# Optimization experiments

Hardware: AMD Instinct MI355X
Metric: run time of the kernel (lower is better)

Reference implementation:

```python
import math
import jax, jax.numpy as jnp
from jax import lax


D_MODEL = 1024
BATCH = 4
SEQ = 8192
DEPTH = 2

A_HEADS = 4
A_HEAD_DIM = 64
A_V_DIM = 2 * A_HEAD_DIM
A_WIDTH = A_HEADS * A_V_DIM
A_COLS = 3 * A_WIDTH
R_HEAD = 64
R_WIDTH = D_MODEL - A_WIDTH
R_HEADS = R_WIDTH // R_HEAD
N_DIR = 2
DECAY_LORA = 64
ICL_LORA = 64
GATE_LORA = 128
R_COLS = 3 * R_WIDTH + N_DIR * (DECAY_LORA + ICL_LORA) + GATE_LORA
R_SPLITS = (R_WIDTH, 2 * R_WIDTH, 3 * R_WIDTH,
            3 * R_WIDTH + N_DIR * DECAY_LORA,
            3 * R_WIDTH + N_DIR * (DECAY_LORA + ICL_LORA))
IN_COLS = A_COLS + R_COLS
D_FF = 4 * D_MODEL
ROPE_THETA = 10000.0
Q_BLOCK = 128
NORM_EPS = 1e-6
SUBLN_EPS = 1e-5
GN_EPS = 64e-5
N_MOD = 6


def rmsnorm(x, g, eps=NORM_EPS):
    x32 = x.astype(jnp.float32)
    y = x32 * lax.rsqrt(jnp.mean(x32 * x32, axis=-1, keepdims=True) + eps)
    return (y * g.astype(jnp.float32)).astype(x.dtype)


def rope_tables(seq, dim):
    inv = 1.0 / (ROPE_THETA ** (jnp.arange(0, dim, 2, dtype=jnp.float32) / dim))
    ang = jnp.arange(seq, dtype=jnp.float32)[:, None] * inv[None, :]
    return jnp.cos(ang), jnp.sin(ang)


def apply_rope(t, cos, sin):
    t32 = t.astype(jnp.float32)
    half = t.shape[-1] // 2
    t1, t2 = t32[..., :half], t32[..., half:]
    c = cos[None, :, None, None, :]
    s = sin[None, :, None, None, :]
    return jnp.concatenate([t1 * c - t2 * s, t1 * s + t2 * c], axis=-1).astype(t.dtype)


def diff_attention(zq, zk, zv, lam_q1, lam_k1, lam_q2, lam_k2, subln_w, lam_init):
    f32 = jnp.float32
    B, S, _ = zq.shape
    q = zq.reshape(B, S, A_HEADS, 2, A_HEAD_DIM)
    k = zk.reshape(B, S, A_HEADS, 2, A_HEAD_DIM)
    v = zv.reshape(B, S, A_HEADS, A_V_DIM)
    cos, sin = rope_tables(S, A_HEAD_DIM)
    q = apply_rope(q, cos, sin)
    k = apply_rope(k, cos, sin)
    lam = (jnp.exp(jnp.sum(lam_q1.astype(f32) * lam_k1.astype(f32)))
           - jnp.exp(jnp.sum(lam_q2.astype(f32) * lam_k2.astype(f32))) + lam_init)
    n_blocks = S // Q_BLOCK
    qb = q.reshape(B, n_blocks, Q_BLOCK, A_HEADS, 2, A_HEAD_DIM).swapaxes(0, 1)
    scale = A_HEAD_DIM ** -0.5

    def block(q_blk):
        s = jnp.einsum('bqhcd,bkhcd->bhcqk', q_blk, k).astype(f32) * scale
        p = jax.nn.softmax(s, axis=-1)
        w = p[:, :, 0] - lam * p[:, :, 1]
        return jnp.einsum('bhqk,bkhe->bqhe', w.astype(v.dtype), v)

    o = lax.map(block, qb)
    o = o.swapaxes(0, 1).reshape(B, S, A_HEADS, A_V_DIM).astype(f32)
    o = o * lax.rsqrt(jnp.mean(o * o, axis=-1, keepdims=True) + SUBLN_EPS)
    o = o * subln_w.astype(f32) * (1.0 - lam_init)
    return o.reshape(B, S, A_WIDTH).astype(zq.dtype)


def centred_shift_mix(z, mu):
    zp = jnp.pad(z, ((0, 0), (1, 1), (0, 0)))
    nb = 0.5 * (zp[:, :-2] + zp[:, 2:])
    return z + mu.astype(z.dtype) * (nb - z)


def rwkv7_step(state, inp):
    r_t, w_t, k_t, v_t, kk_t, a_t = inp
    sa = jnp.einsum('dbhvk,dbhk->dbhv', state, kk_t)
    state = (state * w_t[..., None, :]
             - sa[..., :, None] * (kk_t * a_t)[..., None, :]
             + v_t[..., :, None] * k_t[..., None, :])
    y = jnp.einsum('dbhvk,dbhk->dbhv', state, r_t)
    return state, y


def rwkv7_bidirectional(z, mu, w0, w2, a0, a2, g2, k_k, k_a, r_k, lnx_w, lnx_b):
    f32 = jnp.float32
    B, S, _ = z.shape
    z = centred_shift_mix(z, mu)
    r, k, v, zd, za, zg = jnp.split(z.astype(f32), R_SPLITS, axis=-1)
    zd = zd.reshape(B, S, N_DIR, DECAY_LORA)
    za = za.reshape(B, S, N_DIR, ICL_LORA)
    wl = w0.astype(f32) + jnp.einsum('bsdr,drc->bsdc', jnp.tanh(zd), w2.astype(f32))
    wl = -jax.nn.softplus(-wl) - 0.5
    decay = jnp.exp(-jnp.exp(wl))
    a = jax.nn.sigmoid(a0.astype(f32) + jnp.einsum('bsdr,drc->bsdc', za, a2.astype(f32)))
    g = jnp.einsum('bsr,rc->bsc', jax.nn.sigmoid(zg), g2.astype(f32))
    heads = lambda t: t.reshape(t.shape[:-1] + (R_HEADS, R_HEAD))
    kk = heads(k * k_k.astype(f32))
    kk = kk / jnp.maximum(jnp.sqrt(jnp.sum(kk * kk, axis=-1, keepdims=True)), 1e-12)
    kd = k[:, :, None, :] * (1.0 + (a - 1.0) * k_a.astype(f32))
    rh, vh = heads(r), heads(v)
    decay_h, a_h, kd_h = heads(decay), heads(a), heads(kd)

    def dir_shared(t):
        return jnp.stack([t, jnp.flip(t, 1)], 0).transpose(2, 0, 1, 3, 4)

    def dir_own(t):
        return jnp.stack([t[:, :, 0], jnp.flip(t[:, :, 1], 1)], 0).transpose(2, 0, 1, 3, 4)

    xs = (dir_shared(rh), dir_own(decay_h), dir_own(kd_h),
          dir_shared(vh), dir_shared(kk), dir_own(a_h))
    state0 = jnp.zeros((N_DIR, B, R_HEADS, R_HEAD, R_HEAD), f32)
    _, ys = lax.scan(rwkv7_step, state0, xs)
    y = (ys[:, 0] + jnp.flip(ys[:, 1], 0)).transpose(1, 0, 2, 3)
    mean = jnp.mean(y, axis=-1, keepdims=True)
    var = jnp.mean(jnp.square(y - mean), axis=-1, keepdims=True)
    y = ((y - mean) * lax.rsqrt(var + GN_EPS)).reshape(B, S, R_WIDTH)
    y = y * lnx_w.astype(f32) + lnx_b.astype(f32)
    bonus = jnp.sum(rh[:, :, None] * kd_h * r_k.astype(f32), axis=-1, keepdims=True) * vh[:, :, None]
    y = y + jnp.sum(bonus, axis=2).reshape(B, S, R_WIDTH)
    return (y * g).astype(z.dtype)


def setup_inputs(seed: int = 0) -> dict:
    key = jax.random.key(seed)
    ks = iter(jax.random.split(key, 32))
    L, D, f32 = DEPTH, D_MODEL, jnp.float32

    def nrm(shape, scale):
        return jax.random.normal(next(ks), shape, f32) * scale

    x = nrm((BATCH, SEQ, D), 1.0)
    c = nrm((BATCH, D), 1.0)
    w_ada = nrm((L, D, N_MOD * D), 0.5 * D ** -0.5)
    b_ada = nrm((L, N_MOD * D), 0.02)
    norm1 = 1.0 + nrm((L, D), 0.02)
    norm2 = 1.0 + nrm((L, D), 0.02)
    w_in = nrm((L, D, IN_COLS), D ** -0.5)
    w_out = nrm((L, D, D), D ** -0.5)
    lam_q1 = nrm((L, A_HEAD_DIM), 0.1)
    lam_k1 = nrm((L, A_HEAD_DIM), 0.1)
    lam_q2 = nrm((L, A_HEAD_DIM), 0.1)
    lam_k2 = nrm((L, A_HEAD_DIM), 0.1)
    subln_w = 1.0 + nrm((L, A_V_DIM), 0.02)
    tshift_mu = jax.random.uniform(next(ks), (L, R_COLS), f32)
    ramp = (jnp.arange(R_WIDTH, dtype=f32) / (R_WIDTH - 1)) ** 0.9
    decay_w0 = (-6.0 + 5.0 * ramp + 0.5)[None, None, :] + nrm((L, N_DIR, R_WIDTH), 0.3)
    decay_w2 = nrm((L, N_DIR, DECAY_LORA, R_WIDTH), 0.5 * DECAY_LORA ** -0.5)
    icl_a0 = nrm((L, N_DIR, R_WIDTH), 0.3)
    icl_a2 = nrm((L, N_DIR, ICL_LORA, R_WIDTH), ICL_LORA ** -0.5)
    gate_g2 = nrm((L, GATE_LORA, R_WIDTH), GATE_LORA ** -0.5)
    k_k = 0.85 + nrm((L, R_WIDTH), 0.05)
    k_a = 1.0 + nrm((L, R_WIDTH), 0.05)
    r_k = nrm((L, R_HEADS, R_HEAD), 0.1)
    lnx_w = 1.0 + nrm((L, R_WIDTH), 0.02)
    lnx_b = nrm((L, R_WIDTH), 0.02)
    w_up = nrm((L, D, D_FF), D ** -0.5)
    w_down = nrm((L, D_FF, D), D_FF ** -0.5)
    norm_f = 1.0 + nrm((D,), 0.02)
    return {'x': x, 'c': c, 'w_ada': w_ada, 'b_ada': b_ada, 'norm1': norm1, 'norm2': norm2,
            'w_in': w_in, 'w_out': w_out, 'lam_q1': lam_q1, 'lam_k1': lam_k1,
            'lam_q2': lam_q2, 'lam_k2': lam_k2, 'subln_w': subln_w, 'tshift_mu': tshift_mu,
            'decay_w0': decay_w0, 'decay_w2': decay_w2, 'icl_a0': icl_a0, 'icl_a2': icl_a2,
            'gate_g2': gate_g2, 'k_k': k_k, 'k_a': k_a, 'r_k': r_k, 'lnx_w': lnx_w,
            'lnx_b': lnx_b, 'w_up': w_up, 'w_down': w_down, 'norm_f': norm_f}


def reference(x, c, w_ada, b_ada, norm1, norm2, w_in, w_out, lam_q1, lam_k1, lam_q2, lam_k2,
              subln_w, tshift_mu, decay_w0, decay_w2, icl_a0, icl_a2, gate_g2, k_k, k_a, r_k,
              lnx_w, lnx_b, w_up, w_down, norm_f):
    for l in range(DEPTH):
        lam_init = 0.8 - 0.6 * math.exp(-0.3 * l)
        mod = jax.nn.silu(c) @ w_ada[l] + b_ada[l]
        sh1, sc1, gt1, sh2, sc2, gt2 = [m[:, None, :] for m in jnp.split(mod, N_MOD, axis=-1)]
        h = rmsnorm(x, norm1[l]) * (1.0 + sc1) + sh1
        proj = jnp.einsum('bsd,dc->bsc', h, w_in[l])
        zq = proj[..., :A_WIDTH]
        zk = proj[..., A_WIDTH:2 * A_WIDTH]
        zv = proj[..., 2 * A_WIDTH:A_COLS]
        zr = proj[..., A_COLS:]
        att = diff_attention(zq, zk, zv, lam_q1[l], lam_k1[l], lam_q2[l], lam_k2[l],
                             subln_w[l], lam_init)
        rec = rwkv7_bidirectional(zr, tshift_mu[l], decay_w0[l], decay_w2[l], icl_a0[l],
                                  icl_a2[l], gate_g2[l], k_k[l], k_a[l], r_k[l],
                                  lnx_w[l], lnx_b[l])
        mix = jnp.einsum('bsd,de->bse', jnp.concatenate([att, rec], axis=-1), w_out[l])
        x = x + gt1 * mix
        h = rmsnorm(x, norm2[l]) * (1.0 + sc2) + sh2
        u = jnp.square(jax.nn.relu(jnp.einsum('bsd,df->bsf', h, w_up[l])))
        x = x + gt2 * jnp.einsum('bsf,fd->bsd', u, w_down[l])
    return rmsnorm(x, norm_f)
```

## Files before the change

kernel.hip:

```cpp
#include <hip/hip_runtime.h>
#include <hip/hip_bf16.h>
#include <hip/hip_cooperative_groups.h>
#include <cstdio>
#include <cmath>
namespace cg = cooperative_groups;

#define DEVI __device__ __forceinline__
using bf16 = __hip_bfloat16;
typedef short bf16x8 __attribute__((ext_vector_type(8)));
typedef short s16x4 __attribute__((ext_vector_type(4)));
typedef float f32x16 __attribute__((ext_vector_type(16)));
typedef float f32x4 __attribute__((ext_vector_type(4)));
typedef unsigned u32x4 __attribute__((ext_vector_type(4)));
typedef unsigned u32x2 __attribute__((ext_vector_type(2)));
typedef float f32x2 __attribute__((ext_vector_type(2)));

constexpr int NTOK = 32768, SEQ = 8192, DM = 1024, LDP = 3456, DFF = 4096;
constexpr int NTHR = 512;
constexpr size_t MiB = 1024 * 1024;
constexpr size_t OFF_WT_IN = 0;
constexpr size_t OFF_WT_OUT = OFF_WT_IN + (size_t)3456 * 1024 * 2;
constexpr size_t OFF_WT_UP = OFF_WT_OUT + (size_t)1024 * 1024 * 2;
constexpr size_t OFF_WT_DOWN = OFF_WT_UP + (size_t)4096 * 1024 * 2;
constexpr size_t OFF_W2T = OFF_WT_DOWN + (size_t)4096 * 1024 * 2;
// ... 16 lines not shown
  const float *x, *c, *w_ada, *b_ada, *norm1, *norm2, *w_in, *w_out, *lam_q1, *lam_k1, *lam_q2, *lam_k2, *subln_w, *tshift_mu,
      *decay_w0, *decay_w2, *icl_a0, *icl_a2, *gate_g2, *k_k, *k_a, *r_k, *lnx_w, *lnx_b, *w_up, *w_down, *norm_f;
  float* out;
  char* ws;
  float inv_freq[32];
};

DEVI void grid_barrier(unsigned* bar, unsigned& target) {
  asm volatile("s_waitcnt vmcnt(0) lgkmcnt(0)" ::: "memory");
  __syncthreads();
  target += gridDim.x;
  if (threadIdx.x == 0) {
    __builtin_amdgcn_fence(__ATOMIC_RELEASE, "agent");
    asm volatile("s_waitcnt vmcnt(0)" ::: "memory");
    __hip_atomic_fetch_add(bar, 1u, __ATOMIC_RELAXED, __HIP_MEMORY_SCOPE_AGENT);
    while (__hip_atomic_load(bar, __ATOMIC_RELAXED, __HIP_MEMORY_SCOPE_AGENT) < target) __builtin_amdgcn_s_sleep(2);
    __builtin_amdgcn_fence(__ATOMIC_ACQUIRE, "agent");
    asm volatile("s_waitcnt vmcnt(0)" ::: "memory");
  }
  __syncthreads();
}
#define GSYNC() grid_barrier(gbar, gtarget)
struct Params;
#define GAS __attribute__((address_space(1)))
template <class T> DEVI T* launder(T* q) { unsigned long long u = (unsigned long long)q; asm volatile("" : "+v"(u)); return (T*)(GAS T*)u; }
DEVI char* ws_launder(char* w) { return launder(w); }
#define WSV(p) ws_launder((p).ws)
DEVI int tid_opaque() { int t = threadIdx.x; asm volatile("" : "+v"(t)); return t; }
DEVI int crow(int r, int hi) { return (r & 3) + 8 * (r >> 2) + 4 * hi; }
DEVI unsigned cvtpk(float lo, float hi) {
  unsigned r; asm volatile("v_cvt_pk_bf16_f32 %0, %1, %2" : "=v"(r) : "v"(lo), "v"(hi)); return r;
}
DEVI unsigned short f2bf(float x) { return (unsigned short)(cvtpk(x, 0.f) & 0xffffu); }
DEVI float bf2f(unsigned short u) { return __uint_as_float(((unsigned)u) << 16); }
DEVI float bflo(unsigned u) { return __uint_as_float(u << 16); }
DEVI float bfhi(unsigned u) { return __uint_as_float(u & 0xffff0000u); }
template <int CTRL> DEVI float dppf(float x) {
  return __builtin_bit_cast(float, __builtin_amdgcn_mov_dpp(__builtin_bit_cast(int, x), CTRL, 0xf, 0xf, true));
}
DEVI float red8(float x) { x += dppf<0xB1>(x); x += dppf<0x4E>(x); x += dppf<0x141>(x); return x; }
DEVI float red16(float x) { x = red8(x); x += dppf<0x128>(x); return x; }
DEVI float red64(float x) { x = red16(x); x += __shfl_xor(x, 16); x += __shfl_xor(x, 32); return x; }
DEVI float sigmoidf_(float x) { return 1.f / (1.f + __expf(-x)); }
DEVI void unpack8(u32x4 v, float* f) {
  f[0] = bflo(v[0]); f[1] = bfhi(v[0]); f[2] = bflo(v[1]); f[3] = bfhi(v[1]);
  f[4] = bflo(v[2]); f[5] = bfhi(v[2]); f[6] = bflo(v[3]); f[7] = bfhi(v[3]);
}
// ... 103 lines not shown
#pragma unroll
    for (int j = 0; j < 4; ++j) { v[j] = *(const f32x4*)&x[(size_t)row * DM + j * 256 + lane * 4]; ss += v[j][0] * v[j][0] + v[j][1] * v[j][1] + v[j][2] * v[j][2] + v[j][3] * v[j][3]; }
    ss = red64(ss);
    const float rstd = rsqrtf(ss * (1.f / 1024.f) + 1e-6f);
#pragma unroll
    for (int j = 0; j < 4; ++j) {
      const int col = j * 256 + lane * 4;
      const f32x4 g4 = *(const f32x4*)&g[col];
      f32x4 o = {v[j][0] * rstd * g4[0], v[j][1] * rstd * g4[1], v[j][2] * rstd * g4[2], v[j][3] * rstd * g4[3]};
#ifdef SANITIZE
      for (int e = 0; e < 4; ++e) if (!(fabsf(o[e]) < 1e30f)) o[e] = 0.f;
#endif
      *(f32x4*)&x[(size_t)row * DM + col] = o;
    }
  }
}

template <class Epi>
DEVI void gemm_tile(const bf16* __restrict__ A, int lda, const bf16* __restrict__ Bt, int ldb, int K, int m0, int n0, char* lds, Epi&& epi) {
  const int tid = tid_opaque(), wid = tid >> 6, lane = tid & 63, r32 = lane & 31, hi = lane >> 5;
  const int wm = wid >> 1, wn = wid & 1;
  char* As = lds; char* Bs = lds + 65536;
  f32x16 acc00 = {}, acc01 = {}, acc02 = {}, acc03 = {}, acc10 = {}, acc11 = {}, acc12 = {}, acc13 = {};
  const int lrow = tid >> 3, lch = tid & 7;
  const bf16* Ag = A + (size_t)(m0 + lrow) * lda + lch * 8;
  const bf16* Bg = Bt + (size_t)(n0 + lrow) * ldb + lch * 8;
  const int wsw = lrow * 128 + ((lch ^ ((lrow >> 1) & 7)) * 16);
  bf16x8 ra0, ra1, ra2, ra3, rb0, rb1, rb2, rb3;
#define GLOAD(k0) do { ra0 = *(const bf16x8*)(Ag + (k0)); ra1 = *(const bf16x8*)(Ag + (size_t)64 * lda + (k0)); \
    ra2 = *(const bf16x8*)(Ag + (size_t)128 * lda + (k0)); ra3 = *(const bf16x8*)(Ag + (size_t)192 * lda + (k0)); \
    rb0 = *(const bf16x8*)(Bg + (k0)); rb1 = *(const bf16x8*)(Bg + (size_t)64 * ldb + (k0)); \
    rb2 = *(const bf16x8*)(Bg + (size_t)128 * ldb + (k0)); rb3 = *(const bf16x8*)(Bg + (size_t)192 * ldb + (k0)); } while (0)
#define LWRITE(buf) do { char* a_ = As + (buf) * 32768 + wsw; char* b_ = Bs + (buf) * 32768 + wsw; \
    *(bf16x8*)(a_) = ra0; *(bf16x8*)(a_ + 64 * 128) = ra1; *(bf16x8*)(a_ + 128 * 128) = ra2; *(bf16x8*)(a_ + 192 * 128) = ra3; \
    *(bf16x8*)(b_) = rb0; *(bf16x8*)(b_ + 64 * 128) = rb1; *(bf16x8*)(b_ + 128 * 128) = rb2; *(bf16x8*)(b_ + 192 * 128) = rb3; } while (0)
  const int KT = K >> 6;
  const int arow0 = wm * 64 + r32, arow1 = arow0 + 32, brow0 = wn * 128 + r32;
  const int asw = (arow0 >> 1) & 7;
  const int bsw = (brow0 >> 1) & 7;
  GLOAD(0); LWRITE(0); __syncthreads();
#pragma unroll 2
  for (int kt = 0; kt < KT; ++kt) {
    if (kt + 1 < KT) GLOAD((kt + 1) * 64);
    const char* Ab = As + (kt & 1) * 32768; const char* Bb = Bs + (kt & 1) * 32768;
#pragma unroll
    for (int kk = 0; kk < 4; ++kk) {
      const int ch = kk * 2 + hi;
      const bf16x8 a0 = *(const bf16x8*)(Ab + arow0 * 128 + ((ch ^ asw) * 16));
      const bf16x8 a1 = *(const bf16x8*)(Ab + arow1 * 128 + ((ch ^ asw) * 16));
      const bf16x8 b0 = *(const bf16x8*)(Bb + brow0 * 128 + ((ch ^ bsw) * 16));
      const bf16x8 b1 = *(const bf16x8*)(Bb + (brow0 + 32) * 128 + ((ch ^ bsw) * 16));
      const bf16x8 b2 = *(const bf16x8*)(Bb + (brow0 + 64) * 128 + ((ch ^ bsw) * 16));
      const bf16x8 b3 = *(const bf16x8*)(Bb + (brow0 + 96) * 128 + ((ch ^ bsw) * 16));
      acc00 = __builtin_amdgcn_mfma_f32_32x32x16_bf16(b0, a0, acc00, 0, 0, 0);
      acc01 = __builtin_amdgcn_mfma_f32_32x32x16_bf16(b1, a0, acc01, 0, 0, 0);
      acc02 = __builtin_amdgcn_mfma_f32_32x32x16_bf16(b2, a0, acc02, 0, 0, 0);
      acc03 = __builtin_amdgcn_mfma_f32_32x32x16_bf16(b3, a0, acc03, 0, 0, 0);
      acc10 = __builtin_amdgcn_mfma_f32_32x32x16_bf16(b0, a1, acc10, 0, 0, 0);
      acc11 = __builtin_amdgcn_mfma_f32_32x32x16_bf16(b1, a1, acc11, 0, 0, 0);
      acc12 = __builtin_amdgcn_mfma_f32_32x32x16_bf16(b2, a1, acc12, 0, 0, 0);
      acc13 = __builtin_amdgcn_mfma_f32_32x32x16_bf16(b3, a1, acc13, 0, 0, 0);
    }
    if (kt + 1 < KT) LWRITE((kt + 1) & 1);
    __syncthreads();
  }
#undef GLOAD
#undef LWRITE
  const int mw = m0 + wm * 64 + r32, nw = n0 + wn * 128;
  epi(acc00, acc01, acc02, acc03, mw, nw, hi);
  epi(acc10, acc11, acc12, acc13, mw + 32, nw, hi);
}
DEVI u32x2 pk4(float a, float b, float c, float d) { u32x2 r = {cvtpk(a, b), cvtpk(c, d)}; return r; }

constexpr float ATT_SCALE = 0.125f;
constexpr float ATT_THR = 8.f;
constexpr int SHM_V = 64 * 128 * 2, SHM_K = 64 * 128 * 2;
#define KSWZ(row, colB) ((row) * 256 + ((colB) ^ (((row) & 7) << 4)))
#define SBAR() __builtin_amdgcn_sched_barrier(0)
DEVI void partialSM(f32x16& p0, f32x16& p1, float& m_reg, float& mn, float& alpha) {
  constexpr float C = ATT_SCALE * 1.4426950408889634f;
  float pmax = p0[0];
#pragma unroll
  for (int r = 1; r < 16; ++r) pmax = fmaxf(pmax, p0[r]);
#pragma unroll
  for (int r = 0; r < 16; ++r) pmax = fmaxf(pmax, p1[r]);
  { auto rr = __builtin_amdgcn_permlane32_swap(__float_as_uint(pmax), __float_as_uint(pmax), false, false);
    pmax = fmaxf(__uint_as_float(rr[0]), __uint_as_float(rr[1])); }
  if (__builtin_expect(__all(pmax - m_reg <= ATT_THR / ATT_SCALE), 1)) { mn = m_reg; alpha = 1.f; }
  else { mn = fmaxf(m_reg, pmax); alpha = __builtin_amdgcn_exp2f((m_reg - mn) * C); m_reg = mn; }
  const float mnC = -mn * C;
#pragma unroll
  for (int r = 0; r < 16; ++r) p0[r] = __builtin_amdgcn_exp2f(fmaf(p0[r], C, mnC));
#pragma unroll
  for (int r = 0; r < 16; ++r) p1[r] = __builtin_amdgcn_exp2f(fmaf(p1[r], C, mnC));
}
DEVI void finishSM(f32x16& p0, f32x16& p1, float alpha, float& l_reg, bf16x8& pa0, bf16x8& pa1, bf16x8& pa2, bf16x8& pa3) {
  float ps = 0;
#pragma unroll
  for (int r = 0; r < 16; ++r) ps += p0[r];
#pragma unroll
  for (int r = 0; r < 16; ++r) ps += p1[r];
// ... 34 lines not shown
  char* V_lds = lds; char* K_lds = lds + 2 * SHM_V;
  float* wsl = (float*)(lds + 2 * SHM_V + 2 * SHM_K) + wid * 64; float* li_l = wsl; float* al_l = wsl + 32;
  const size_t rowQ = (size_t)b * SEQ + (size_t)qb * 128 + wq * 32;
  const bf16* Kh = PJ + (size_t)b * SEQ * LDP + 512 + h * 128;
  float m1 = -1e30f, l1 = 0; f32x16 o1[4] = {}; bf16x8 qr[4];
  { const bf16* Qw = PJ + (rowQ + r32) * LDP + h * 128 + cmp * 64 + hi * 8;
#pragma unroll
    for (int d0 = 0; d0 < 4; ++d0) qr[d0] = *(const bf16x8*)(Qw + d0 * 16); }
  const int sr = tid >> 4, sc = (tid & 15) * 8, vst0 = v_st(sr, sc), vst1 = v_st(32 + sr, sc);
  const int vb0 = (int)(uintptr_t)V_lds + v_rd_base(lane);
  int kof0[4], kof1[4];
#pragma unroll
  for (int d0 = 0; d0 < 4; ++d0) { const int cb = ((cmp * 4 + d0) * 16 + hi * 8) * 2; kof0[d0] = KSWZ(r32, cb); kof1[d0] = KSWZ(32 + r32, cb); }
  bf16x8 vs0, vs1, ks0, ks1;
  const bf16* kpA = Kh + (size_t)sr * LDP + sc; const bf16* kpB = kpA + (size_t)32 * LDP;
  kpA = launder(kpA); kpB = launder(kpB);
#define SLOAD() do { vs0 = *(const bf16x8*)(kpA + 512); vs1 = *(const bf16x8*)(kpB + 512); ks0 = *(const bf16x8*)(kpA); ks1 = *(const bf16x8*)(kpB); \
    kpA += (size_t)64 * LDP; kpB += (size_t)64 * LDP; } while (0)
#define SWRITE(bb) do { *(bf16x8*)(V_lds + (bb) * SHM_V + vst0) = vs0; *(bf16x8*)(V_lds + (bb) * SHM_V + vst1) = vs1; const int kc = sc * 2; \
    *(bf16x8*)(K_lds + (bb) * SHM_K + KSWZ(sr, kc)) = ks0; *(bf16x8*)(K_lds + (bb) * SHM_K + KSWZ(32 + sr, kc)) = ks1; } while (0)
#define RESC(a, o) do { if (__any((a) < 1.f)) { if (hi == 0) al_l[r32] = (a); asm volatile("s_waitcnt lgkmcnt(0)" ::: "memory"); \
    _Pragma("unroll") for (int d = 0; d < 4; ++d) _Pragma("unroll") for (int r = 0; r < 16; ++r) o[d][r] *= al_l[crow(r, hi)]; } } while (0)
  constexpr int NT = SEQ / 64;
  SLOAD(); SWRITE(0); __syncthreads();
  for (int j = 0; j < NT; ++j) {
    if (j + 1 < NT) SLOAD();
    const char* Kb = K_lds + (j & 1) * SHM_K; const int vb = vb0 + (j & 1) * SHM_V;
    f32x16 p0 = {}, p1 = {}; float mn, al; bf16x8 pa0, pa1, pa2, pa3;
#pragma unroll
    for (int d0 = 0; d0 < 4; ++d0) {
      const bf16x8 b0 = *reinterpret_cast<const bf16x8*>(Kb + kof0[d0]);
      const bf16x8 b1 = *reinterpret_cast<const bf16x8*>(Kb + kof1[d0]);
      p0 = __builtin_amdgcn_mfma_f32_32x32x16_bf16(b0, qr[d0], p0, 0, 0, 0);
      p1 = __builtin_amdgcn_mfma_f32_32x32x16_bf16(b1, qr[d0], p1, 0, 0, 0);
    }
    partialSM(p0, p1, m1, mn, al);
    RESC(al, o1);
    finishSM(p0, p1, al, l1, pa0, pa1, pa2, pa3); SBAR();
    pv_d0(o1, vb, pa0, pa1, pa2, pa3);
    if (j + 1 < NT) SWRITE((j + 1) & 1);
    __syncthreads();
  }
#undef SLOAD
#undef SWRITE
#undef RESC
  if (hi == 0) li_l[r32] = (cmp ? lam : 1.f) / l1;
  asm volatile("s_waitcnt lgkmcnt(0)" ::: "memory");
#pragma unroll
  for (int r = 0; r < 16; ++r) { const float c1 = li_l[crow(r, hi)];
#pragma unroll
    for (int d = 0; d < 4; ++d) o1[d][r] *= c1; }
  float* X = (float*)lds + wq * 4096 + lane;
  if (cmp == 1) {
#pragma unroll
    for (int d = 0; d < 4; ++d)
#pragma unroll
      for (int r = 0; r < 16; ++r) X[(d * 16 + r) * 64] = o1[d][r];
  }
  __syncthreads();
  if (cmp == 0 && do_store) {
    float sw[4];
#pragma unroll
    for (int d = 0; d < 4; ++d) sw[d] = subw[d * 32 + r32] * one_m_li;
    bf16* Ow = PJ + (rowQ + 4 * hi) * LDP + h * 128 + r32;
#pragma unroll
// ... 49 lines not shown
}

constexpr int SC_T = 16;
constexpr int SC_DIR = 5 * SC_T * 64 + SC_T * 8;
constexpr int SC_BUF = 2 * SC_DIR;
constexpr int SC_SY = 2 * SC_BUF;
struct ScRaw { u32x2 c0, c1, c2, au, om; };
#define SC_BAR() asm volatile("s_waitcnt lgkmcnt(0)\n\ts_barrier" ::: "memory")
template <int MODE>
DEVI void phase_scan(const Params& p, int l, char* lds) {
  const bf16* PJ = (const bf16*)(WSV(p) + OFF_U);
  const bf16* Aa = (const bf16*)(WSV(p) + OFF_A);
  const _Float16* OM = (const _Float16*)(WSV(p) + OFF_OMW);
  _Float16* YH = (_Float16*)(WSV(p) + OFF_H);
  const bf16* VV = (const bf16*)(WSV(p) + OFF_ZL);
  float* L = (float*)lds;
  const int tid = tid_opaque(), wid = tid >> 6, lane = tid & 63, l16 = lane & 15;
  const bool producer = wid >= 4;
  const int stid = tid & 255;
  const int wdir = (wid >> 1) & 1, rowl = (wid & 1) * 4 + (lane >> 4);
  const int si = stid >> 4, sn = (stid & 15) * 4;
  constexpr int NCH = SEQ / SC_T;
  for (int it = blockIdx.x; it < 256; it += gridDim.x) {
    const int q8 = it & 7, h = (it >> 3) & 7, b = it >> 6;
    const int cbase = h * 64 + sn;
    float kk4[4], ka4[4];
#pragma unroll
    for (int j = 0; j < 4; ++j) { kk4[j] = p.k_k[l * 512 + cbase + j]; ka4[j] = p.k_a[l * 512 + cbase + j]; }
    f32x2 Sa = {0.f, 0.f}, Sb = {0.f, 0.f};
    ScRaw xa0, xb0, xa1, xb1;
#define SC_LOAD(chk_, d_, RW) do { const int s = (chk_) * SC_T + si; const int pos = (d_) ? (SEQ - 1 - s) : s; const size_t R = (size_t)b * SEQ + pos; \
      const bf16* base = PJ + R * LDP + 512 + cbase; \
      RW.c0 = *(const u32x2*)(base); RW.c1 = *(const u32x2*)(base + 512); RW.c2 = *(const u32x2*)(VV + R * 512 + cbase); \
      RW.au = *(const u32x2*)&Aa[(R * 2 + (d_)) * 512 + cbase]; RW.om = *(const u32x2*)&OM[(R * 2 + (d_)) * 512 + cbase]; } while (0)
#define SC_PROC(buf_, d_, RW) do { float* sd = L + (buf_) * SC_BUF + (d_) * SC_DIR; \
      const float rc[4] = {bflo(RW.c0[0]), bfhi(RW.c0[0]), bflo(RW.c0[1]), bfhi(RW.c0[1])}; \
      const float kc[4] = {bflo(RW.c1[0]), bfhi(RW.c1[0]), bflo(RW.c1[1]), bfhi(RW.c1[1])}; \
      const float a4[4] = {bflo(RW.au[0]), bfhi(RW.au[0]), bflo(RW.au[1]), bfhi(RW.au[1])}; \
      typedef _Float16 h4 __attribute__((ext_vector_type(4))); const h4 om = __builtin_bit_cast(h4, RW.om); \
      float kq[4], ssq = 0.f; \
      _Pragma("unroll") for (int j = 0; j < 4; ++j) { kq[j] = kc[j] * kk4[j]; ssq += kq[j] * kq[j]; } \
      ssq = red16(ssq); \
      const float inv = rsqrtf(fmaxf(ssq, 1e-24f)); \
      f32x4 w4, k4, b4, kd4, r4; \
      _Pragma("unroll") for (int j = 0; j < 4; ++j) { const float kap = kq[j] * inv; \
        w4[j] = 1.f - (float)om[j]; k4[j] = kap; b4[j] = kap * a4[j]; kd4[j] = kc[j] * (1.f + (a4[j] - 1.f) * ka4[j]); r4[j] = rc[j]; } \
      const int o = si * 64 + sn; \
// ... 137 lines not shown
#ifdef SAN_A
    for (int j = 0; j < 8; ++j) { if (!FIN(a0[j])) a0[j] = 0.f; if (!FIN(a1[j])) a1[j] = 0.f; }
#endif
#ifdef SAN_G
    for (int j = 0; j < 8; ++j) if (!FIN(g8[j])) g8[j] = 0.f;
#endif
#ifdef SAN_RKV
    for (int j = 0; j < 8; ++j) { if (!FIN(rr[j])) rr[j] = 0.f; if (!FIN(kk[j])) kk[j] = 0.f; if (!FIN(vv[j])) vv[j] = 0.f; }
#endif
    float bs = 0;
#pragma unroll
    for (int j = 0; j < 8; ++j) {
      const float kds = kk[j] * ((1.f + (a0[j] - 1.f) * ka[j]) + (1.f + (a1[j] - 1.f) * ka[j]));
      bs += rr[j] * kds * rk[j];
    }
    bs = red8(bs);
    float o[8];
#pragma unroll
    for (int j = 0; j < 8; ++j) o[j] = (y[j] * rstd * lw[j] + lb[j] + bs * vv[j]) * g8[j];
    *(u32x4*)&PJ[(size_t)R * LDP + 512 + c0] = pack8(o);
  }
}

#define WT_IN ((bf16*)(WSV(p) + OFF_WT_IN))
#define WT_OUT ((bf16*)(WSV(p) + OFF_WT_OUT))
#define WT_UP ((bf16*)(WSV(p) + OFF_WT_UP))
#define WT_DOWN ((bf16*)(WSV(p) + OFF_WT_DOWN))
#define W2T ((bf16*)(WSV(p) + OFF_W2T))
#define A2T ((bf16*)(WSV(p) + OFF_A2T))
#define G2T ((bf16*)(WSV(p) + OFF_G2T))
#define PJ ((bf16*)(WSV(p) + OFF_U))
#define U PJ
#define ZL ((bf16*)(WSV(p) + OFF_ZL))
#define H ((bf16*)(WSV(p) + OFF_H))
#define OMW ((_Float16*)(WSV(p) + OFF_OMW))
#define AA ((bf16*)(WSV(p) + OFF_A))
#define GG ((bf16*)(WSV(p) + OFF_G))
#define MODP ((const float*)(WSV(p) + OFF_MOD))
#define cosT ((const float*)(WSV(p) + OFF_COS))
#define sinT ((const float*)(WSV(p) + OFF_SIN))
__global__ void __launch_bounds__(NTHR) fwd_megakernel(Params p) {
  extern __shared__ __attribute__((aligned(16))) char lds[];
  cg::grid_group grid = cg::this_grid();
  const int nb = gridDim.x, bid = blockIdx.x;
  unsigned* gbar = (unsigned*)(p.ws + OFF_BAR); unsigned gtarget = 0;
  grid.sync();
  phase_mod(p, lds);
  phase_rope(p);
  phase_conv(p, 0, lds);
  GSYNC();

  for (int l = 0; l < 2; ++l) {
    const float* xin = (l == 0) ? p.x : p.out;
    const float* modl = launder(MODP + (size_t)l * 4 * 6144);
    if (l > 0) phase_conv(p, l, lds);
    phase_norm(xin, p.norm1 + l * DM, modl, 0, 1024, H);
    GSYNC();
#ifdef REP_G1
    for (int rep = 0; rep < 2; ++rep)
#endif
    for (int it = bid; it < 128 * 14; it += nb) {
      const int mt = it / 14, nt = it % 14;
      gemm_tile(H, DM, WT_IN, DM, DM, mt * 256, nt * 256, lds,
        [&](f32x16& c0, f32x16& c1, f32x16& c2, f32x16& c3, int m, int nw, int hi) {
          if (nw >= LDP) return;
          bf16* dst = PJ + (size_t)m * LDP + nw + 4 * hi;
          if (nw < 1024) {
            const int pos = m & (SEQ - 1);
            const float* ct = cosT + pos * 32 + 4 * hi; const float* st = sinT + pos * 32 + 4 * hi;
#pragma unroll
            for (int g = 0; g < 4; ++g) {
              const f32x4 cs = *(const f32x4*)(ct + 8 * g), sn = *(const f32x4*)(st + 8 * g);
              *(u32x2*)(dst + 8 * g) = pk4(c0[4 * g] * cs[0] - c1[4 * g] * sn[0], c0[4 * g + 1] * cs[1] - c1[4 * g + 1] * sn[1],
                                           c0[4 * g + 2] * cs[2] - c1[4 * g + 2] * sn[2], c0[4 * g + 3] * cs[3] - c1[4 * g + 3] * sn[3]);
              *(u32x2*)(dst + 32 + 8 * g) = pk4(c0[4 * g] * sn[0] + c1[4 * g] * cs[0], c0[4 * g + 1] * sn[1] + c1[4 * g + 1] * cs[1],
                                                c0[4 * g + 2] * sn[2] + c1[4 * g + 2] * cs[2], c0[4 * g + 3] * sn[3] + c1[4 * g + 3] * cs[3]);
              *(u32x2*)(dst + 64 + 8 * g) = pk4(c2[4 * g] * cs[0] - c3[4 * g] * sn[0], c2[4 * g + 1] * cs[1] - c3[4 * g + 1] * sn[1],
                                                c2[4 * g + 2] * cs[2] - c3[4 * g + 2] * sn[2], c2[4 * g + 3] * cs[3] - c3[4 * g + 3] * sn[3]);
              *(u32x2*)(dst + 96 + 8 * g) = pk4(c2[4 * g] * sn[0] + c3[4 * g] * cs[0], c2[4 * g + 1] * sn[1] + c3[4 * g + 1] * cs[1],
                                                c2[4 * g + 2] * sn[2] + c3[4 * g + 2] * cs[2], c2[4 * g + 3] * sn[3] + c3[4 * g + 3] * cs[3]);
            }
          } else {
#pragma unroll
            for (int g = 0; g < 4; ++g) {
              *(u32x2*)(dst + 8 * g) = pk4(c0[4 * g], c0[4 * g + 1], c0[4 * g + 2], c0[4 * g + 3]);
              *(u32x2*)(dst + 32 + 8 * g) = pk4(c1[4 * g], c1[4 * g + 1], c1[4 * g + 2], c1[4 * g + 3]);
              *(u32x2*)(dst + 64 + 8 * g) = pk4(c2[4 * g], c2[4 * g + 1], c2[4 * g + 2], c2[4 * g + 3]);
              *(u32x2*)(dst + 96 + 8 * g) = pk4(c3[4 * g], c3[4 * g + 1], c3[4 * g + 2], c3[4 * g + 3]);
            }
          }
        });
    }
    GSYNC();
    phase_zl(p, l);
    {
      float s1 = 0, s2 = 0;
      for (int i = 0; i < 64; ++i) { s1 += p.lam_q1[l * 64 + i] * p.lam_k1[l * 64 + i]; s2 += p.lam_q2[l * 64 + i] * p.lam_k2[l * 64 + i]; }
      const float lam_init = 0.8f - 0.6f * expf(-0.3f * (float)l);
      const float lam = expf(s1) - expf(s2) + lam_init;
#ifndef SKIP_ATT
#ifdef REP_ATT
      for (int rep = 0; rep < 2; ++rep) {
      const bool dst_ = rep == 1;
#else
      { const bool dst_ = true;
#endif
      if (nb == 256) {
        const int xcd = bid & 7, jj = bid >> 3;
#pragma unroll 1
        for (int i4 = 0; i4 < 4; ++i4) {
          {
            const int bh = xcd + 8 * (i4 >> 1), qb = jj + 32 * (i4 & 1);
            attn_item(PJ, bh >> 2, bh & 3, qb, lam, 1.f - lam_init, p.subln_w + l * 128, lds, dst_);
          }
        }
      } else {
#pragma unroll 1
        for (int it = bid; it < 1024; it += nb) attn_item(PJ, it >> 8, (it >> 6) & 3, it & 63, lam, 1.f - lam_init, p.subln_w + l * 128, lds, dst_);
      }
      }
#endif
    }
    GSYNC();
    for (int it = bid; it < 5 * 256; it += nb) {
      const int g = it / 256, t = it % 256, mt = t >> 1, nt = t & 1, d = g & 1;
      const bf16* Ap; const bf16* Bp; int ldb, KK;
      if (g < 2) { Ap = ZL + d * 64; Bp = W2T + d * 512 * 64; ldb = 64; KK = 64; }
      else if (g < 4) { Ap = ZL + 128 + d * 64; Bp = A2T + d * 512 * 64; ldb = 64; KK = 64; }
      else { Ap = ZL + 256; Bp = G2T; ldb = 128; KK = 128; }
      const float* w0 = p.decay_w0 + (size_t)(l * 2 + d) * 512; const float* a0 = p.icl_a0 + (size_t)(l * 2 + d) * 512;
      gemm_tile(Ap, 384, Bp, ldb, KK, mt * 256, nt * 256, lds,
        [&](f32x16& c0, f32x16& c1, f32x16& c2, f32x16& c3, int m, int nw, int hi) {
          auto tile_ = [&](const f32x16& c, const int j) {
#pragma unroll
            for (int gq = 0; gq < 4; ++gq) {
              const int col = nw + 32 * j + 8 * gq + 4 * hi;
              float o[4];
              if (g < 2) {
                const f32x4 w0c = *(const f32x4*)&w0[col];
#pragma unroll
                for (int e = 0; e < 4; ++e) {
                  const float nx = -(c[4 * gq + e] + w0c[e]);
                  const float sp = fmaxf(nx, 0.f) + __logf(1.f + __expf(-fabsf(nx)));
                  const float ee = __expf(-sp - 0.5f);
                  o[e] = ee < 0.03125f ? ee * (1.f - ee * (0.5f - ee * (1.f / 6.f - ee * (1.f / 24.f)))) : 1.f - __expf(-ee);
                }
                typedef _Float16 h4 __attribute__((ext_vector_type(4)));
                h4 hv = {(_Float16)o[0], (_Float16)o[1], (_Float16)o[2], (_Float16)o[3]};
                *(h4*)&OMW[((size_t)m * 2 + d) * 512 + col] = hv;
              } else if (g < 4) {
                const f32x4 a0c = *(const f32x4*)&a0[col];
#pragma unroll
                for (int e = 0; e < 4; ++e) o[e] = 1.f / (1.f + __expf(-(c[4 * gq + e] + a0c[e])));
                *(u32x2*)&AA[((size_t)m * 2 + d) * 512 + col] = pk4(o[0], o[1], o[2], o[3]);
              } else {
                *(u32x2*)&GG[(size_t)m * 512 + col] = pk4(c[4 * gq], c[4 * gq + 1], c[4 * gq + 2], c[4 * gq + 3]);
              }
            }
                    };
          tile_(c0, 0); tile_(c1, 1); tile_(c2, 2); tile_(c3, 3);

        });
    }
    GSYNC();
    phase_mix(p, l);
    GSYNC();
#ifndef SKIP_SCAN
#ifdef REP_SCAN
    phase_scan<REP_SCAN>(p, l, lds);
#endif
    phase_scan<0>(p, l, lds);
#endif
    GSYNC();
#ifndef SKIP_POST
    phase_post(p, l);
#endif
    GSYNC();
    for (int it = bid; it < 128 * 4; it += nb) {
      const int mt = it >> 2, nt = it & 3;
      gemm_tile(PJ, LDP, WT_OUT, DM, DM, mt * 256, nt * 256, lds,
        [&](f32x16& c0, f32x16& c1, f32x16& c2, f32x16& c3, int m, int nw, int hi) {
          const int b = m >> 13; const float* gt = modl + b * 6144 + 2048 + nw + 4 * hi;
          const float* xi = xin + (size_t)m * DM + nw + 4 * hi; float* xo = p.out + (size_t)m * DM + nw + 4 * hi;
          auto tile_ = [&](const f32x16& c, const int j) {
#pragma unroll
            for (int g = 0; g < 4; ++g) {
              const f32x4 x4 = *(const f32x4*)(xi + 32 * j + 8 * g), g4 = *(const f32x4*)(gt + 32 * j + 8 * g);
              f32x4 o = {x4[0] + g4[0] * c[4 * g], x4[1] + g4[1] * c[4 * g + 1], x4[2] + g4[2] * c[4 * g + 2], x4[3] + g4[3] * c[4 * g + 3]};
              *(f32x4*)(xo + 32 * j + 8 * g) = o;
            }
                    };
          tile_(c0, 0); tile_(c1, 1); tile_(c2, 2); tile_(c3, 3);

        });
    }
    GSYNC();
    phase_norm(p.out, p.norm2 + l * DM, modl, 3072, 4096, H);
    GSYNC();
#ifdef REP_UP
    for (int rep = 0; rep < 2; ++rep)
#endif
    for (int it = bid; it < 128 * 16; it += nb) {
      const int mt = it >> 4, nt = it & 15;
      gemm_tile(H, DM, WT_UP, DM, DM, mt * 256, nt * 256, lds,
        [&](f32x16& c0, f32x16& c1, f32x16& c2, f32x16& c3, int m, int nw, int hi) {
          bf16* dst = U + (size_t)m * DFF + nw + 4 * hi;
          auto tile_ = [&](const f32x16& c, const int j) {
#pragma unroll
            for (int g = 0; g < 4; ++g) {
              const float u0 = fmaxf(c[4 * g], 0.f), u1 = fmaxf(c[4 * g + 1], 0.f), u2 = fmaxf(c[4 * g + 2], 0.f), u3 = fmaxf(c[4 * g + 3], 0.f);
              *(u32x2*)(dst + 32 * j + 8 * g) = pk4(u0 * u0, u1 * u1, u2 * u2, u3 * u3);
            }
                    };
          tile_(c0, 0); tile_(c1, 1); tile_(c2, 2); tile_(c3, 3);

        });
    }
    GSYNC();
    for (int it = bid; it < 128 * 4; it += nb) {
      const int mt = it >> 2, nt = it & 3;
      gemm_tile(U, DFF, WT_DOWN, DFF, DFF, mt * 256, nt * 256, lds,
        [&](f32x16& c0, f32x16& c1, f32x16& c2, f32x16& c3, int m, int nw, int hi) {
          const int b = m >> 13; const float* gt = modl + b * 6144 + 5120 + nw + 4 * hi;
          float* xo = p.out + (size_t)m * DM + nw + 4 * hi;
          auto tile_ = [&](const f32x16& c, const int j) {
#pragma unroll
            for (int g = 0; g < 4; ++g) {
              const f32x4 x4 = *(const f32x4*)(xo + 32 * j + 8 * g), g4 = *(const f32x4*)(gt + 32 * j + 8 * g);
              f32x4 o = {x4[0] + g4[0] * c[4 * g], x4[1] + g4[1] * c[4 * g + 1], x4[2] + g4[2] * c[4 * g + 2], x4[3] + g4[3] * c[4 * g + 3]};
              *(f32x4*)(xo + 32 * j + 8 * g) = o;
            }
                    };
          tile_(c0, 0); tile_(c1, 1); tile_(c2, 2); tile_(c3, 3);

        });
    }
    GSYNC();
  }
  phase_final_norm(p.out, p.norm_f);
}

extern "C" void kernel_launch(void* const* d_in, const int* in_sizes, int n_in, void* d_out, int out_size, void* d_ws, size_t ws_size,
                              hipStream_t stream) {
  static int grid_blocks = 0;
  if (n_in != 27 || ws_size < WS_NEED) { fprintf(stderr, "kernel_launch: bad n_in %d or ws_size %zu (< %zu)\n", n_in, ws_size, (size_t)WS_NEED); return; }
  if (!grid_blocks) {
    int dev = 0, cus = 0, per_cu = 0;
    hipGetDevice(&dev);
    hipDeviceGetAttribute(&cus, hipDeviceAttributeMultiprocessorCount, dev);
    hipFuncSetAttribute((const void*)fwd_megakernel, hipFuncAttributeMaxDynamicSharedMemorySize, LDS_BYTES);
    hipOccupancyMaxActiveBlocksPerMultiprocessor(&per_cu, fwd_megakernel, NTHR, LDS_BYTES);
    if (per_cu < 1) per_cu = 1;
    if (per_cu > 1) per_cu = 1;
    grid_blocks = cus * per_cu;
  }
  Params p{};
  const float** pp = (const float**)&p;
  for (int i = 0; i < 27; ++i) pp[i] = (const float*)d_in[i];
  p.out = (float*)d_out; p.ws = (char*)d_ws;
  for (int i = 0; i < 32; ++i) p.inv_freq[i] = 1.0f / powf(10000.0f, (float)(2 * i) / 64.0f);
  hipMemsetAsync((char*)d_ws + OFF_BAR, 0, 256, stream);
// ... 5 lines not shown
```

Measured before the change: 8.044 ms.

## Use direct global-to-LDS loads, software-pipeline attention, and XCD-aware tile mapping

The GEMM tile now loads A/B straight into LDS with global_load_lds, with the swizzle moved onto the global address, instead of staging through registers. Its inner loop is rewritten to double-buffer LDS fragment reads against MFMAs, with sched barriers between the groups. The attention loop is unrolled by two so the QK^T of the next tile overlaps softmax/PV of the current one. GEMM tiles are also remapped per XCD for L2 locality, the scan work order is permuted, and REP_* debug repeat macros are added. The risks are extra synchronisation, register pressure, and the tile mapping's assumption of a 256-block grid.

```diff
diff --git a/kernel.hip b/kernel.hip
--- a/kernel.hip
+++ b/kernel.hip
@@ -62,7 +62,9 @@
 }
 #define GSYNC() grid_barrier(gbar, gtarget)
 struct Params;
+#define SBAR() __builtin_amdgcn_sched_barrier(0)
 #define GAS __attribute__((address_space(1)))
+#define LAS __attribute__((address_space(3)))
 template <class T> DEVI T* launder(T* q) { unsigned long long u = (unsigned long long)q; asm volatile("" : "+v"(u)); return (T*)(GAS T*)u; }
 DEVI char* ws_launder(char* w) { return launder(w); }
 #define WSV(p) ws_launder((p).ws)
@@ -212,50 +214,48 @@
   const int wm = wid >> 1, wn = wid & 1;
   char* As = lds; char* Bs = lds + 65536;
   f32x16 acc00 = {}, acc01 = {}, acc02 = {}, acc03 = {}, acc10 = {}, acc11 = {}, acc12 = {}, acc13 = {};
-  const int lrow = tid >> 3, lch = tid & 7;
-  const bf16* Ag = A + (size_t)(m0 + lrow) * lda + lch * 8;
-  const bf16* Bg = Bt + (size_t)(n0 + lrow) * ldb + lch * 8;
-  const int wsw = lrow * 128 + ((lch ^ ((lrow >> 1) & 7)) * 16);
-  bf16x8 ra0, ra1, ra2, ra3, rb0, rb1, rb2, rb3;
-#define GLOAD(k0) do { ra0 = *(const bf16x8*)(Ag + (k0)); ra1 = *(const bf16x8*)(Ag + (size_t)64 * lda + (k0)); \
-    ra2 = *(const bf16x8*)(Ag + (size_t)128 * lda + (k0)); ra3 = *(const bf16x8*)(Ag + (size_t)192 * lda + (k0)); \
-    rb0 = *(const bf16x8*)(Bg + (k0)); rb1 = *(const bf16x8*)(Bg + (size_t)64 * ldb + (k0)); \
-    rb2 = *(const bf16x8*)(Bg + (size_t)128 * ldb + (k0)); rb3 = *(const bf16x8*)(Bg + (size_t)192 * ldb + (k0)); } while (0)
-#define LWRITE(buf) do { char* a_ = As + (buf) * 32768 + wsw; char* b_ = Bs + (buf) * 32768 + wsw; \
-    *(bf16x8*)(a_) = ra0; *(bf16x8*)(a_ + 64 * 128) = ra1; *(bf16x8*)(a_ + 128 * 128) = ra2; *(bf16x8*)(a_ + 192 * 128) = ra3; \
-    *(bf16x8*)(b_) = rb0; *(bf16x8*)(b_ + 64 * 128) = rb1; *(bf16x8*)(b_ + 128 * 128) = rb2; *(bf16x8*)(b_ + 192 * 128) = rb3; } while (0)
+  const int lrow = tid >> 3, lch = tid & 7, gch = lch ^ ((lrow >> 1) & 7);
+  const bf16* Ag = A + (size_t)(m0 + lrow) * lda + gch * 8;
+  const bf16* Bg = Bt + (size_t)(n0 + lrow) * ldb + gch * 8;
+#define GLDS(buf, k0) do { char* a_ = As + (buf) * 32768 + wid * 1024; char* b_ = Bs + (buf) * 32768 + wid * 1024; \
+    _Pragma("unroll") for (int i_ = 0; i_ < 4; ++i_) { \
+      __builtin_amdgcn_global_load_lds((const GAS unsigned*)(Ag + (size_t)(64 * i_) * lda + (k0)), (LAS unsigned*)(a_ + i_ * 8192), 16, 0, 0); \
+      __builtin_amdgcn_global_load_lds((const GAS unsigned*)(Bg + (size_t)(64 * i_) * ldb + (k0)), (LAS unsigned*)(b_ + i_ * 8192), 16, 0, 0); } } while (0)
   const int KT = K >> 6;
   const int arow0 = wm * 64 + r32, arow1 = arow0 + 32, brow0 = wn * 128 + r32;
   const int asw = (arow0 >> 1) & 7;
   const int bsw = (brow0 >> 1) & 7;
-  GLOAD(0); LWRITE(0); __syncthreads();
+  GLDS(0, 0); asm volatile("s_waitcnt vmcnt(0)" ::: "memory"); __syncthreads();
 #pragma unroll 2
   for (int kt = 0; kt < KT; ++kt) {
-    if (kt + 1 < KT) GLOAD((kt + 1) * 64);
+    if (kt + 1 < KT) GLDS((kt + 1) & 1, (kt + 1) * 64);
     const char* Ab = As + (kt & 1) * 32768; const char* Bb = Bs + (kt & 1) * 32768;
-#pragma unroll
-    for (int kk = 0; kk < 4; ++kk) {
-      const int ch = kk * 2 + hi;
-      const bf16x8 a0 = *(const bf16x8*)(Ab + arow0 * 128 + ((ch ^ asw) * 16));
-      const bf16x8 a1 = *(const bf16x8*)(Ab + arow1 * 128 + ((ch ^ asw) * 16));
-      const bf16x8 b0 = *(const bf16x8*)(Bb + brow0 * 128 + ((ch ^ bsw) * 16));
-      const bf16x8 b1 = *(const bf16x8*)(Bb + (brow0 + 32) * 128 + ((ch ^ bsw) * 16));
-      const bf16x8 b2 = *(const bf16x8*)(Bb + (brow0 + 64) * 128 + ((ch ^ bsw) * 16));
-      const bf16x8 b3 = *(const bf16x8*)(Bb + (brow0 + 96) * 128 + ((ch ^ bsw) * 16));
-      acc00 = __builtin_amdgcn_mfma_f32_32x32x16_bf16(b0, a0, acc00, 0, 0, 0);
-      acc01 = __builtin_amdgcn_mfma_f32_32x32x16_bf16(b1, a0, acc01, 0, 0, 0);
-      acc02 = __builtin_amdgcn_mfma_f32_32x32x16_bf16(b2, a0, acc02, 0, 0, 0);
-      acc03 = __builtin_amdgcn_mfma_f32_32x32x16_bf16(b3, a0, acc03, 0, 0, 0);
-      acc10 = __builtin_amdgcn_mfma_f32_32x32x16_bf16(b0, a1, acc10, 0, 0, 0);
-      acc11 = __builtin_amdgcn_mfma_f32_32x32x16_bf16(b1, a1, acc11, 0, 0, 0);
-      acc12 = __builtin_amdgcn_mfma_f32_32x32x16_bf16(b2, a1, acc12, 0, 0, 0);
-      acc13 = __builtin_amdgcn_mfma_f32_32x32x16_bf16(b3, a1, acc13, 0, 0, 0);
-    }
-    if (kt + 1 < KT) LWRITE((kt + 1) & 1);
+#define FRAGS(KK, A0, A1, B0, B1, B2, B3) do { const int ch_ = (KK) * 2 + hi; \
+      A0 = *(const bf16x8*)(Ab + arow0 * 128 + ((ch_ ^ asw) * 16)); A1 = *(const bf16x8*)(Ab + arow1 * 128 + ((ch_ ^ asw) * 16)); \
+      B0 = *(const bf16x8*)(Bb + brow0 * 128 + ((ch_ ^ bsw) * 16)); B1 = *(const bf16x8*)(Bb + (brow0 + 32) * 128 + ((ch_ ^ bsw) * 16)); \
+      B2 = *(const bf16x8*)(Bb + (brow0 + 64) * 128 + ((ch_ ^ bsw) * 16)); B3 = *(const bf16x8*)(Bb + (brow0 + 96) * 128 + ((ch_ ^ bsw) * 16)); } while (0)
+#define MMAS(A0, A1, B0, B1, B2, B3) do { \
+      acc00 = __builtin_amdgcn_mfma_f32_32x32x16_bf16(B0, A0, acc00, 0, 0, 0); acc01 = __builtin_amdgcn_mfma_f32_32x32x16_bf16(B1, A0, acc01, 0, 0, 0); \
+      acc02 = __builtin_amdgcn_mfma_f32_32x32x16_bf16(B2, A0, acc02, 0, 0, 0); acc03 = __builtin_amdgcn_mfma_f32_32x32x16_bf16(B3, A0, acc03, 0, 0, 0); \
+      acc10 = __builtin_amdgcn_mfma_f32_32x32x16_bf16(B0, A1, acc10, 0, 0, 0); acc11 = __builtin_amdgcn_mfma_f32_32x32x16_bf16(B1, A1, acc11, 0, 0, 0); \
+      acc12 = __builtin_amdgcn_mfma_f32_32x32x16_bf16(B2, A1, acc12, 0, 0, 0); acc13 = __builtin_amdgcn_mfma_f32_32x32x16_bf16(B3, A1, acc13, 0, 0, 0); } while (0)
+    {
+      bf16x8 xa0, xa1, xb0, xb1, xb2, xb3, ya0, ya1, yb0, yb1, yb2, yb3;
+      FRAGS(0, xa0, xa1, xb0, xb1, xb2, xb3);
+      FRAGS(1, ya0, ya1, yb0, yb1, yb2, yb3); SBAR();
+      MMAS(xa0, xa1, xb0, xb1, xb2, xb3); SBAR();
+      FRAGS(2, xa0, xa1, xb0, xb1, xb2, xb3); SBAR();
+      MMAS(ya0, ya1, yb0, yb1, yb2, yb3); SBAR();
+      FRAGS(3, ya0, ya1, yb0, yb1, yb2, yb3); SBAR();
+      MMAS(xa0, xa1, xb0, xb1, xb2, xb3); SBAR();
+      MMAS(ya0, ya1, yb0, yb1, yb2, yb3);
+    }
+#undef FRAGS
+#undef MMAS
+    asm volatile("s_waitcnt vmcnt(0)" ::: "memory");
     __syncthreads();
   }
-#undef GLOAD
-#undef LWRITE
+#undef GLDS
   const int mw = m0 + wm * 64 + r32, nw = n0 + wn * 128;
   epi(acc00, acc01, acc02, acc03, mw, nw, hi);
   epi(acc10, acc11, acc12, acc13, mw + 32, nw, hi);
@@ -266,7 +266,6 @@
 constexpr float ATT_THR = 8.f;
 constexpr int SHM_V = 64 * 128 * 2, SHM_K = 64 * 128 * 2;
 #define KSWZ(row, colB) ((row) * 256 + ((colB) ^ (((row) & 7) << 4)))
-#define SBAR() __builtin_amdgcn_sched_barrier(0)
 DEVI void partialSM(f32x16& p0, f32x16& p1, float& m_reg, float& mn, float& alpha) {
   constexpr float C = ATT_SCALE * 1.4426950408889634f;
   float pmax = p0[0];
@@ -347,25 +346,39 @@
 #define RESC(a, o) do { if (__any((a) < 1.f)) { if (hi == 0) al_l[r32] = (a); asm volatile("s_waitcnt lgkmcnt(0)" ::: "memory"); \
     _Pragma("unroll") for (int d = 0; d < 4; ++d) _Pragma("unroll") for (int r = 0; r < 16; ++r) o[d][r] *= al_l[crow(r, hi)]; } } while (0)
   constexpr int NT = SEQ / 64;
-  SLOAD(); SWRITE(0); __syncthreads();
-  for (int j = 0; j < NT; ++j) {
-    if (j + 1 < NT) SLOAD();
-    const char* Kb = K_lds + (j & 1) * SHM_K; const int vb = vb0 + (j & 1) * SHM_V;
-    f32x16 p0 = {}, p1 = {}; float mn, al; bf16x8 pa0, pa1, pa2, pa3;
-#pragma unroll
-    for (int d0 = 0; d0 < 4; ++d0) {
-      const bf16x8 b0 = *reinterpret_cast<const bf16x8*>(Kb + kof0[d0]);
-      const bf16x8 b1 = *reinterpret_cast<const bf16x8*>(Kb + kof1[d0]);
-      p0 = __builtin_amdgcn_mfma_f32_32x32x16_bf16(b0, qr[d0], p0, 0, 0, 0);
-      p1 = __builtin_amdgcn_mfma_f32_32x32x16_bf16(b1, qr[d0], p1, 0, 0, 0);
-    }
-    partialSM(p0, p1, m1, mn, al);
-    RESC(al, o1);
-    finishSM(p0, p1, al, l1, pa0, pa1, pa2, pa3); SBAR();
-    pv_d0(o1, vb, pa0, pa1, pa2, pa3);
-    if (j + 1 < NT) SWRITE((j + 1) & 1);
-    __syncthreads();
-  }
+#define QKT(P0, P1, KB) do { P0 = f32x16{}; P1 = f32x16{}; \
+    _Pragma("unroll") for (int d0 = 0; d0 < 4; ++d0) { \
+      const bf16x8 b0 = *reinterpret_cast<const bf16x8*>((KB) + kof0[d0]); const bf16x8 b1 = *reinterpret_cast<const bf16x8*>((KB) + kof1[d0]); \
+      P0 = __builtin_amdgcn_mfma_f32_32x32x16_bf16(b0, qr[d0], P0, 0, 0, 0); P1 = __builtin_amdgcn_mfma_f32_32x32x16_bf16(b1, qr[d0], P1, 0, 0, 0); } } while (0)
+#define SWAIT() asm volatile("s_waitcnt vmcnt(0)" ::: "memory")
+  f32x16 pA0, pA1, pB0, pB1; float mnA, mnB, alA, alB; bf16x8 pa0, pa1, pa2, pa3;
+  SLOAD(); SWAIT(); SWRITE(0); __syncthreads();
+  QKT(pA0, pA1, K_lds); partialSM(pA0, pA1, m1, mnA, alA);
+  SLOAD(); SWAIT(); SWRITE(1); __syncthreads();
+#pragma unroll 1
+  for (int j = 1; j + 1 < NT; j += 2) {
+    SBAR(); QKT(pB0, pB1, K_lds + SHM_K);
+    finishSM(pA0, pA1, alA, l1, pa0, pa1, pa2, pa3); SBAR();
+    SLOAD(); SBAR();
+    pv_d0(o1, vb0, pa0, pa1, pa2, pa3); partialSM(pB0, pB1, m1, mnB, alB);
+    __syncthreads(); SWAIT(); SWRITE(0);
+    RESC(alB, o1); __syncthreads();
+    SBAR(); QKT(pA0, pA1, K_lds);
+    finishSM(pB0, pB1, alB, l1, pa0, pa1, pa2, pa3); SBAR();
+    SLOAD(); SBAR();
+    pv_d0(o1, vb0 + SHM_V, pa0, pa1, pa2, pa3); partialSM(pA0, pA1, m1, mnA, alA);
+    __syncthreads(); SWAIT(); SWRITE(1);
+    RESC(alA, o1); __syncthreads();
+  }
+  SBAR(); QKT(pB0, pB1, K_lds + SHM_K);
+  finishSM(pA0, pA1, alA, l1, pa0, pa1, pa2, pa3); SBAR();
+  pv_d0(o1, vb0, pa0, pa1, pa2, pa3); partialSM(pB0, pB1, m1, mnB, alB);
+  __syncthreads(); RESC(alB, o1);
+  finishSM(pB0, pB1, alB, l1, pa0, pa1, pa2, pa3); SBAR();
+  pv_d0(o1, vb0 + SHM_V, pa0, pa1, pa2, pa3);
+  __syncthreads();
+#undef QKT
+#undef SWAIT
 #undef SLOAD
 #undef SWRITE
 #undef RESC
@@ -461,7 +474,7 @@
   const int si = stid >> 4, sn = (stid & 15) * 4;
   constexpr int NCH = SEQ / SC_T;
   for (int it = blockIdx.x; it < 256; it += gridDim.x) {
-    const int q8 = it & 7, h = (it >> 3) & 7, b = it >> 6;
+    const int q8 = (it >> 3) & 7, bh_ = (it & 7) + 8 * (it >> 6), h = bh_ & 7, b = bh_ >> 3;
     const int cbase = h * 64 + sn;
     float kk4[4], ka4[4];
 #pragma unroll
@@ -645,6 +658,16 @@
   }
 }
 
+DEVI bool tile_map(int round, int bid, int nb, int nM, int nN, int SM, int SN, int& mt, int& nt) {
+  if (nb == 256) {
+    const int xcd = bid & 7, j = bid >> 3, nsn = nN / SN, st = round * 8 + xcd;
+    if (st >= (nM / SM) * nsn) return false;
+    mt = (st / nsn) * SM + j / SN; nt = (st % nsn) * SN + j % SN; return true;
+  }
+  const int it = round * nb + bid; if (it >= nM * nN) return false;
+  mt = it / nN; nt = it % nN; return true;
+}
+
 #define WT_IN ((bf16*)(WSV(p) + OFF_WT_IN))
 #define WT_OUT ((bf16*)(WSV(p) + OFF_WT_OUT))
 #define WT_UP ((bf16*)(WSV(p) + OFF_WT_UP))
@@ -678,12 +701,15 @@
     const float* modl = launder(MODP + (size_t)l * 4 * 6144);
     if (l > 0) phase_conv(p, l, lds);
     phase_norm(xin, p.norm1 + l * DM, modl, 0, 1024, H);
+#ifdef REP_EW
+    phase_norm(xin, p.norm1 + l * DM, modl, 0, 1024, H);
+#endif
     GSYNC();
 #ifdef REP_G1
     for (int rep = 0; rep < 2; ++rep)
 #endif
-    for (int it = bid; it < 128 * 14; it += nb) {
-      const int mt = it / 14, nt = it % 14;
+    for (int rnd = 0;; ++rnd) {
+      int mt, nt; if (!tile_map(rnd, bid, nb, 128, 14, 16, 2, mt, nt)) break;
       gemm_tile(H, DM, WT_IN, DM, DM, mt * 256, nt * 256, lds,
         [&](f32x16& c0, f32x16& c1, f32x16& c2, f32x16& c3, int m, int nw, int hi) {
           if (nw >= LDP) return;
@@ -716,6 +742,9 @@
     }
     GSYNC();
     phase_zl(p, l);
+#ifdef REP_EW
+    phase_zl(p, l);
+#endif
     {
       float s1 = 0, s2 = 0;
       for (int i = 0; i < 64; ++i) { s1 += p.lam_q1[l * 64 + i] * p.lam_k1[l * 64 + i]; s2 += p.lam_q2[l * 64 + i] * p.lam_k2[l * 64 + i]; }
@@ -745,6 +774,9 @@
 #endif
     }
     GSYNC();
+#ifdef REP_LORA
+    for (int rep = 0; rep < 2; ++rep)
+#endif
     for (int it = bid; it < 5 * 256; it += nb) {
       const int g = it / 256, t = it % 256, mt = t >> 1, nt = t & 1, d = g & 1;
       const bf16* Ap; const bf16* Bp; int ldb, KK;
@@ -787,6 +819,9 @@
     }
     GSYNC();
     phase_mix(p, l);
+#ifdef REP_EW
+    phase_mix(p, l);
+#endif
     GSYNC();
 #ifndef SKIP_SCAN
 #ifdef REP_SCAN
@@ -799,8 +834,8 @@
     phase_post(p, l);
 #endif
     GSYNC();
-    for (int it = bid; it < 128 * 4; it += nb) {
-      const int mt = it >> 2, nt = it & 3;
+    for (int rnd = 0;; ++rnd) {
+      int mt, nt; if (!tile_map(rnd, bid, nb, 128, 4, 8, 4, mt, nt)) break;
       gemm_tile(PJ, LDP, WT_OUT, DM, DM, mt * 256, nt * 256, lds,
         [&](f32x16& c0, f32x16& c1, f32x16& c2, f32x16& c3, int m, int nw, int hi) {
           const int b = m >> 13; const float* gt = modl + b * 6144 + 2048 + nw + 4 * hi;
@@ -819,12 +854,15 @@
     }
     GSYNC();
     phase_norm(p.out, p.norm2 + l * DM, modl, 3072, 4096, H);
+#ifdef REP_EW
+    phase_norm(p.out, p.norm2 + l * DM, modl, 3072, 4096, H);
+#endif
     GSYNC();
 #ifdef REP_UP
     for (int rep = 0; rep < 2; ++rep)
 #endif
-    for (int it = bid; it < 128 * 16; it += nb) {
-      const int mt = it >> 4, nt = it & 15;
+    for (int rnd = 0;; ++rnd) {
+      int mt, nt; if (!tile_map(rnd, bid, nb, 128, 16, 4, 8, mt, nt)) break;
       gemm_tile(H, DM, WT_UP, DM, DM, mt * 256, nt * 256, lds,
         [&](f32x16& c0, f32x16& c1, f32x16& c2, f32x16& c3, int m, int nw, int hi) {
           bf16* dst = U + (size_t)m * DFF + nw + 4 * hi;
@@ -840,8 +878,8 @@
         });
     }
     GSYNC();
-    for (int it = bid; it < 128 * 4; it += nb) {
-      const int mt = it >> 2, nt = it & 3;
+    for (int rnd = 0;; ++rnd) {
+      int mt, nt; if (!tile_map(rnd, bid, nb, 128, 4, 8, 4, mt, nt)) break;
       gemm_tile(U, DFF, WT_DOWN, DFF, DFF, mt * 256, nt * 256, lds,
         [&](f32x16& c0, f32x16& c1, f32x16& c2, f32x16& c3, int m, int nw, int hi) {
           const int b = m >> 13; const float* gt = modl + b * 6144 + 5120 + nw + 4 * hi;
@@ -860,6 +898,9 @@
     }
     GSYNC();
   }
+#ifdef REP_BAR
+  for (int i = 0; i < 20; ++i) GSYNC();
+#endif
   phase_final_norm(p.out, p.norm_f);
 }
 
```

Result: faster. 7.684 ms (-4.5%).
